# Kernel tuning notes

Measured on AMD Instinct MI355X. Metric: run time of the kernel, lower is better.

Reference implementation:

```python
"""Hybrid autoregressive decoder trunk with DEPTH interleaved layers.

Even layers use a short gated convolution mixer. Odd layers use a mixture of dilated sliding-window attentions. Every token-mixing sub-layer also carries 4 memory cross-attention heads. All head groups of a layer share one combined input projection and one output projection. Each layer is followed by a ConvFFN channel mixer. Every sub-layer is sandwich RMS-normalised, and the post-norm output is added to the residual.

Inputs:
  x          (BATCH, SEQ, D_MODEL) float32   residual stream
  mem        (BATCH, 256, D_MODEL) float32   fixed memory tokens
  positions  (BATCH, SEQ) int32              token positions for rotary
  plus learned parameters (see setup_inputs).
Output: (BATCH, SEQ, D_MODEL).
"""
import jax, jax.numpy as jnp
from jax import lax

D_MODEL = 4096
BATCH = 1
SEQ = 8192
DEPTH = 2

N_MIXERS = 2
HEAD_DIM = 128
N_GROUP_HEADS = D_MODEL // 256
GROUP_WIDTH = N_GROUP_HEADS * HEAD_DIM
DILATED_GROUPS = ((128, 1), (512, 4), (2048, 16))
BLOCK = 128
CONV_WIDTH = 3 * D_MODEL // 4
SHORT_CONV = 3
MEM_TOKENS = 256
MEM_HEADS = 4
MEM_HEAD_DIM = D_MODEL // 16
MEM_WIDTH = MEM_HEADS * MEM_HEAD_DIM
D_FF = 11008
ROPE_THETA = 10000.0
EPS = 1e-6
NEG_INF = -1e30


def rmsnorm(x, g):
    xf = x.astype(jnp.float32)
    y = xf * lax.rsqrt(jnp.mean(xf * xf, axis=-1, keepdims=True) + EPS)
    return (y * g.astype(jnp.float32)).astype(x.dtype)


def causal_dwconv3(u, w):
    up = jnp.pad(u, ((0, 0), (SHORT_CONV - 1, 0), (0, 0)))
    return w[0] * up[:, :-2] + w[1] * up[:, 1:-1] + w[2] * up[:, 2:]


def rope_tables(positions):
    half = HEAD_DIM // 2
    inv_freq = ROPE_THETA ** (-jnp.arange(half, dtype=jnp.float32) * 2.0 / HEAD_DIM)
    ang = positions.astype(jnp.float32)[..., None] * inv_freq
    return jnp.cos(ang)[:, :, None, None, :], jnp.sin(ang)[:, :, None, None, :]


def apply_rope(t, cos, sin):
    tf = t.astype(jnp.float32)
    t1, t2 = jnp.split(tf, 2, axis=-1)
    return jnp.concatenate([t1 * cos - t2 * sin, t2 * cos + t1 * sin], axis=-1).astype(t.dtype)


def memory_attend(q, mem_k, mem_v):
    B, S, _ = q.shape
    qh = q.reshape(B, S, MEM_HEADS, MEM_HEAD_DIM)
    s = jnp.einsum("bshe,bmhe->bhsm", qh, mem_k, preferred_element_type=jnp.float32) * (MEM_HEAD_DIM ** -0.5)
    p = jax.nn.softmax(s, axis=-1).astype(mem_v.dtype)
    o = jnp.einsum("bhsm,bmhe->bshe", p, mem_v)
    return o.reshape(B, S, MEM_WIDTH)


def dilated_window_attention(q, k, v, dilation, steps):
    """Causal dilated sliding window attention.

    Query t attends keys t, t-d, ..., t-steps*d. Keys are gathered by stride: the sequence is split into d residue classes t = m*d + r. Each class is a causal window of `steps` over m, swept in banded blocks (own block + previous block).

    q,k,v (B,S,H,Dh). Returns o (B,S,H,Dh) and log-sum-exp (B,S,H) in float32.
    """
    B, S, H, Dh = q.shape
    L = S // dilation
    nb = -(-L // BLOCK)
    Lp = nb * BLOCK

    def blocks(t):
        t = t.reshape(B, L, dilation, H, Dh)
        t = jnp.pad(t, ((0, 0), (0, Lp - L), (0, 0), (0, 0), (0, 0)))
        return t.reshape(B, nb, BLOCK, dilation, H, Dh)

    def with_prev(t):
        prev = jnp.pad(t, ((0, 0), (1, 0), (0, 0), (0, 0), (0, 0), (0, 0)))[:, :-1]
        return jnp.concatenate([prev, t], axis=2)

    qb = blocks(q)
    kw = with_prev(blocks(k))
    vw = with_prev(blocks(v))
    s = jnp.einsum("bnqrhe,bnkrhe->bnrhqk", qb, kw, preferred_element_type=jnp.float32) * (Dh ** -0.5)
    qi = jnp.arange(BLOCK)[:, None]
    ki = jnp.arange(2 * BLOCK)[None, :]
    back = BLOCK + qi - ki
    blk = jnp.arange(nb)[:, None, None]
    valid = (back >= 0) & (back <= steps) & ((blk > 0) | (ki >= BLOCK))
    s = jnp.where(valid[None, :, None, None], s, NEG_INF)
    m = jnp.max(s, axis=-1, keepdims=True)
    p = jnp.exp(s - m)
    den = jnp.sum(p, axis=-1, keepdims=True)
    o = jnp.einsum("bnrhqk,bnkrhe->bnqrhe", (p / den).astype(v.dtype), vw)
    lse = (m + jnp.log(den))[..., 0]
    o = o.reshape(B, Lp, dilation, H, Dh)[:, :L].reshape(B, S, H, Dh)
    lse = lse.transpose(0, 1, 4, 2, 3).reshape(B, Lp, dilation, H)[:, :L].reshape(B, S, H)
    return o, lse


def short_conv_mixer(xn, w_in, conv_w, w_out, mem_k, mem_v):
    h = xn @ w_in
    b_gate = h[..., :CONV_WIDTH]
    c_gate = h[..., CONV_WIDTH:2 * CONV_WIDTH]
    u = h[..., 2 * CONV_WIDTH:3 * CONV_WIDTH]
    q_mem = h[..., 3 * CONV_WIDTH:]
    y = b_gate * causal_dwconv3(c_gate * u, conv_w)
    y_mem = memory_attend(q_mem, mem_k, mem_v)
    return jnp.concatenate([y, y_mem], axis=-1) @ w_out


def dilated_attention_mixer(xn, w_in, w_out, cos, sin, mem_k, mem_v):
    B, S, _ = xn.shape
    n_self = len(DILATED_GROUPS) * 3 * GROUP_WIDTH
    h = xn @ w_in
    qkv = h[..., :n_self].reshape(B, S, len(DILATED_GROUPS), 3, N_GROUP_HEADS, HEAD_DIM)
    q = apply_rope(qkv[:, :, :, 0], cos, sin)
    k = apply_rope(qkv[:, :, :, 1], cos, sin)
    v = qkv[:, :, :, 2]
    outs, lses = [], []
    for g, (window, dilation) in enumerate(DILATED_GROUPS):
        o, lse = dilated_window_attention(q[:, :, g], k[:, :, g], v[:, :, g], dilation, window // dilation)
        outs.append(o)
        lses.append(lse)
    alpha = jax.nn.softmax(jnp.stack(lses, axis=0), axis=0)
    merged = jnp.sum(alpha[..., None] * jnp.stack(outs, axis=0).astype(jnp.float32), axis=0)
    merged = merged.astype(xn.dtype).reshape(B, S, GROUP_WIDTH)
    y_mem = memory_attend(h[..., n_self:], mem_k, mem_v)
    return jnp.concatenate([merged, y_mem], axis=-1) @ w_out


def conv_ffn(xn, w_gate, w_up, conv_w, w_down):
    g = causal_dwconv3(xn @ w_gate, conv_w)
    return (jax.nn.silu(g) * (xn @ w_up)) @ w_down


def setup_inputs(seed: int = 0) -> dict:
    key = jax.random.key(seed)
    ks = jax.random.split(key, 20)
    f32 = jnp.float32
    n_a = (DEPTH + 1) // 2
    n_b = DEPTH // 2

    def w(k, shape, fan_in):
        return jax.random.normal(k, shape, f32) * (fan_in ** -0.5)

    def gain(k, shape):
        return 1.0 + 0.02 * jax.random.normal(k, shape, f32)

    x = jax.random.normal(ks[0], (BATCH, SEQ, D_MODEL), f32)
    mem = jax.random.normal(ks[1], (BATCH, MEM_TOKENS, D_MODEL), f32)
    offset = jax.random.randint(ks[2], (BATCH, 1), 0, 4096, dtype=jnp.int32)
    positions = offset + jnp.arange(SEQ, dtype=jnp.int32)[None, :]
    n_attn_in = len(DILATED_GROUPS) * 3 * GROUP_WIDTH + MEM_WIDTH
    return {
        "x": x,
        "mem": mem,
        "positions": positions,
        "g_mem": gain(ks[3], (D_MODEL,)),
        "w_mem_kv": w(ks[4], (D_MODEL, 2 * MEM_WIDTH), D_MODEL),
        "g_mix_pre": gain(ks[5], (DEPTH, D_MODEL)),
        "g_mix_post": gain(ks[6], (DEPTH, D_MODEL)),
        "g_ffn_pre": gain(ks[7], (DEPTH, D_MODEL)),
        "g_ffn_post": gain(ks[8], (DEPTH, D_MODEL)),
        "w_conv_in": w(ks[9], (n_a, D_MODEL, 3 * CONV_WIDTH + MEM_WIDTH), D_MODEL),
        "conv_mix_w": w(ks[10], (n_a, SHORT_CONV, CONV_WIDTH), SHORT_CONV),
        "w_conv_out": w(ks[11], (n_a, CONV_WIDTH + MEM_WIDTH, D_MODEL), CONV_WIDTH + MEM_WIDTH),
        "w_attn_in": w(ks[12], (n_b, D_MODEL, n_attn_in), D_MODEL),
        "w_attn_out": w(ks[13], (n_b, GROUP_WIDTH + MEM_WIDTH, D_MODEL), GROUP_WIDTH + MEM_WIDTH),
        "w_ffn_gate": w(ks[14], (DEPTH, D_MODEL, D_FF), D_MODEL),
        "w_ffn_up": w(ks[15], (DEPTH, D_MODEL, D_FF), D_MODEL),
        "conv_ffn_w": w(ks[16], (DEPTH, SHORT_CONV, D_FF), SHORT_CONV),
        "w_ffn_down": w(ks[17], (DEPTH, D_FF, D_MODEL), D_FF),
    }


def reference(x, mem, positions, g_mem, w_mem_kv, g_mix_pre, g_mix_post, g_ffn_pre, g_ffn_post,
              w_conv_in, conv_mix_w, w_conv_out, w_attn_in, w_attn_out,
              w_ffn_gate, w_ffn_up, conv_ffn_w, w_ffn_down):
    B = x.shape[0]
    kv = (rmsnorm(mem, g_mem) @ w_mem_kv).reshape(B, mem.shape[1], 2, MEM_HEADS, MEM_HEAD_DIM)
    mem_k, mem_v = kv[:, :, 0], kv[:, :, 1]
    cos, sin = rope_tables(positions)
    for i in range(DEPTH):
        j = i // N_MIXERS
        xn = rmsnorm(x, g_mix_pre[i])
        if i % N_MIXERS == 0:
            y = short_conv_mixer(xn, w_conv_in[j], conv_mix_w[j], w_conv_out[j], mem_k, mem_v)
        else:
            y = dilated_attention_mixer(xn, w_attn_in[j], w_attn_out[j], cos, sin, mem_k, mem_v)
        x = x + rmsnorm(y, g_mix_post[i])
        xn = rmsnorm(x, g_ffn_pre[i])
        y = conv_ffn(xn, w_ffn_gate[i], w_ffn_up[i], conv_ffn_w[i], w_ffn_down[i])
        x = x + rmsnorm(y, g_ffn_post[i])
    return x
```

## Files before the change

kernel.hip:

```cpp
#include <hip/hip_runtime.h>
#include <cstdio>
#include <cstdint>

#define LAS __attribute__((address_space(3)))
#define GAS __attribute__((address_space(1)))
typedef unsigned short bf16_t;
typedef short bf16x8 __attribute__((ext_vector_type(8)));
typedef short s16x4 __attribute__((ext_vector_type(4)));
typedef float f32x4 __attribute__((ext_vector_type(4)));
typedef unsigned u32x4 __attribute__((ext_vector_type(4)));
typedef unsigned u32x2 __attribute__((ext_vector_type(2)));

constexpr int SEQ = 8192, DM = 4096, DFF = 11008, CW = 3072, MW = 1024, GW = 2048, NMEM = 256, NHEAD = 16, HDIM = 128;
constexpr int N_CI = 3 * CW + MW;
constexpr int N_AI = 9 * GW + MW;
constexpr int N_GU = 2 * DFF;
constexpr int K_CO = CW + MW;
constexpr int K_AO = GW + MW;
constexpr float EPS = 1e-6f;

#ifndef ONE_LAUNCH
#define ONE_LAUNCH 1
#endif
constexpr int NPHASE = 19;

constexpr size_t MiB = 1u << 20;
constexpr size_t WS_CTL = 0, CTL_ZERO_BYTES = 1 * MiB;
constexpr size_t WS_WKV = 1 * MiB;
constexpr size_t WS_WCI = WS_WKV + 16 * MiB;
constexpr size_t WS_WCO = WS_WCI + 80 * MiB;
constexpr size_t WS_WAI = WS_WCO + 32 * MiB;
constexpr size_t WS_WAO = WS_WAI + 152 * MiB;
constexpr size_t WS_WGU = WS_WAO + 24 * MiB;
constexpr size_t WS_WD  = WS_WGU + 2 * 172 * MiB;
constexpr size_t WS_XN  = WS_WD + 2 * 86 * MiB;
constexpr size_t WS_R   = WS_XN + 64 * MiB;
constexpr size_t WS_S   = WS_R + 344 * MiB;
constexpr size_t WS_MEMN = WS_S + 172 * MiB;
constexpr size_t WS_KV  = WS_MEMN + 2 * MiB;
constexpr size_t WS_COS = WS_KV + 1 * MiB;
constexpr size_t WS_SIN = WS_COS + 2 * MiB;
constexpr size_t WS_LSE = WS_SIN + 2 * MiB;
constexpr size_t WS_HALOG = WS_LSE + 2 * MiB;
constexpr size_t WS_FIRSTG = WS_HALOG + 3 * MiB;
constexpr size_t WS_FIRSTU = WS_FIRSTG + 3 * MiB;
constexpr size_t WS_XRES = WS_FIRSTU + 3 * MiB;
constexpr size_t WS_END = WS_XRES + 64 * MiB;
constexpr int CW_BAR = 4096;

constexpr int RING_BYTES = 131072;
constexpr int LDSCTL_OFF = 146432;
constexpr int LDS_BYTES = 147456;

__device__ __forceinline__ unsigned cvt_pk_bf16(float lo, float hi) { unsigned r; asm("v_cvt_pk_bf16_f32 %0, %1, %2" : "=v"(r) : "v"(lo), "v"(hi)); return r; }
__device__ __forceinline__ float bf_lo(unsigned w) { return __uint_as_float(w << 16); }
__device__ __forceinline__ float bf_hi(unsigned w) { return __uint_as_float(w & 0xffff0000u); }
__device__ __forceinline__ int fresh_lane() { int l; asm volatile("v_mbcnt_lo_u32_b32 %0, -1, 0\n\tv_mbcnt_hi_u32_b32 %0, -1, %0" : "=v"(l)); return l; }
__device__ __forceinline__ int fresh_tid() { int t = threadIdx.x; asm volatile("" : "+v"(t)); return t; }
__device__ __forceinline__ float wave_sum(float v) {
#pragma unroll
    for (int o = 1; o < 64; o <<= 1) v += __shfl_xor(v, o);
    return v;
}

__constant__ float INV_FREQ[64] = {
1.000000000e+00f, 8.659643531e-01f, 7.498942018e-01f, 6.493816376e-01f, 5.623413324e-01f, 4.869675338e-01f, 4.216965139e-01f, 3.651741147e-01f, 3.162277639e-01f, 2.738419771e-01f, 2.371373773e-01f, 2.053525001e-01f, 1.778279394e-01f, 1.539926529e-01f, 1.333521456e-01f, 1.154781953e-01f,
1.000000015e-01f, 8.659642935e-02f, 7.498942316e-02f, 6.493816525e-02f, 5.623413250e-02f, 4.869675264e-02f, 4.216964915e-02f, 3.651741147e-02f, 3.162277490e-02f, 2.738419548e-02f, 2.371373773e-02f, 2.053525113e-02f, 1.778279431e-02f, 1.539926510e-02f, 1.333521400e-02f, 1.154781971e-02f,
9.999999776e-03f, 8.659643121e-03f, 7.498942316e-03f, 6.493816152e-03f, 5.623413250e-03f, 4.869675264e-03f, 4.216964822e-03f, 3.651741194e-03f, 3.162277630e-03f, 2.738419687e-03f, 2.371373819e-03f, 2.053525066e-03f, 1.778279431e-03f, 1.539926510e-03f, 1.333521446e-03f, 1.154782018e-03f,
1.000000047e-03f, 8.659643354e-04f, 7.498941850e-04f, 6.493816036e-04f, 5.623413017e-04f, 4.869675322e-04f, 4.216965172e-04f, 3.651741135e-04f, 3.162277571e-04f, 2.738419571e-04f, 2.371373703e-04f, 2.053525095e-04f, 1.778279402e-04f, 1.539926598e-04f, 1.333521504e-04f, 1.154782003e-04f };

namespace pg8 {
constexpr int BM = 256, BK = 64, HALF = 128, HTB = HALF * BK * 2, STAGE_BYTES = 8 * HTB, NXCD = 8, WGM = 8;
__host__ __device__ __forceinline__ int lds_byte(int r, int c) { const int st = (r >> 4) * 2 + (c >> 5), rr = r & 15, cc = c & 31, ob = rr * 64 + cc * 2; return st * 1024 + (ob ^ (((ob >> 9) & 1) << 5)); }
__host__ __device__ __forceinline__ void stage_rc(int b, int& R, int& C) { const int st = b / 1024, sb = b % 1024, swz = sb ^ (((sb >> 9) & 1) << 5); R = (st >> 1) * 16 + swz / 64; C = (st & 1) * 32 + (swz % 64) / 2; }
__host__ __device__ __forceinline__ int perm32(int rho) { const int n = rho >> 4, i = rho & 15; return 8 * (i >> 2) + 4 * n + (i & 3); }

struct Unit { int pm, pn; };
struct SameTileOrder { int n;
    __device__ bool next(int i, Unit& u) const { if (i >= n) return false; u.pm = 0; u.pn = 0; return true; }
    __device__ __forceinline__ void a_ready(const Unit&) const {}
    __device__ __forceinline__ void done(const Unit&) const {} };
struct Gemm { const bf16_t* A; const bf16_t* Bt; int K, lda, ldb; };

struct StaticOrder {
    int nM, nN, nwg, G, c;
    __host__ __device__ void init(int M, int N, int G_, int c_) { nM = M / BM; nN = N / BM; nwg = nM * nN; G = G_; c = c_; }
    __host__ __device__ bool next(int i, Unit& u) const {
        const long L = (long)i * G + c; if (L >= nwg) return false;
        int wgid = (int)L; { const int q = nwg / NXCD, r = nwg % NXCD, xcd = wgid % NXCD, off = wgid / NXCD; wgid = (xcd < r ? xcd * (q + 1) : r * (q + 1) + (xcd - r) * q) + off; }
        const int nig = WGM * nN, gid = wgid / nig, fm = gid * WGM, gsz = (nM - fm) < WGM ? (nM - fm) : WGM;
        u.pm = fm + ((wgid % nig) % gsz); u.pn = (wgid % nig) / gsz; return true;
    }
    __device__ __forceinline__ void a_ready(const Unit&) const {}
    __device__ __forceinline__ void done(const Unit&) const {}
};

struct EpiStore {
    static constexpr bool PERM = true, AFTER_DRAIN = false;
    bf16_t* O; int ldc;
    __device__ __forceinline__ void operator()(const f32x4 (&acc)[2][2][4][2], const Unit& u, int wr, int wc, int fr, int fq) const {
        const int row0 = u.pm * BM + wr * 64 + fr, col0 = u.pn * BM + wc * 32 + 8 * fq;
#pragma unroll
        for (int ai = 0; ai < 2; ++ai)
#pragma unroll
            for (int m = 0; m < 4; ++m) { bf16_t* rowp = O + (size_t)(row0 + ai * HALF + m * 16) * ldc + col0;
#pragma unroll
                for (int bj = 0; bj < 2; ++bj) { const f32x4 v0 = acc[ai][bj][m][0], v1 = acc[ai][bj][m][1];
// ... 185 lines not shown
#pragma unroll
                    for (int n = 0; n < 2; ++n) acc[a][b][m][n] = (f32x4){0.f, 0.f, 0.f, 0.f};
        cur = nxt; cA = nA; cB = nB; ++ui;
        if constexpr (ALIGN_EPI) { if (wr == 1) PG8_BAR; }
    }
    PG8_WAIT_V(0);
    if constexpr (!ALIGN_EPI) { if (wr == 0) PG8_BAR; }
    PG8_BAR;
#undef PG8_SA
#undef PG8_SB
#undef PG8_STAGE
#undef PG8_LDA
#undef PG8_LDB
#undef PG8_MMA
#undef PG8_WAIT_V
#undef PG8_WAIT_L
#undef PG8_BAR
#undef PG8_SCHED
}
}

#define XB_TMO      128
#define XB_XCNT(j)  (256  + 64 * (j))
#define XB_XSUB(j)  (1280 + 64 * (j))
#define XB_XGEN(j)  (2304 + 64 * (j))
#define XB_TOP      3328
#define XB_TOPGEN   3392
#define XCD_BAR_WORDS 3456
#define XB_SPIN_CAP (1u << 18)
__device__ __forceinline__ unsigned xb_ld(unsigned* p)              { return __hip_atomic_load(p, __ATOMIC_RELAXED, __HIP_MEMORY_SCOPE_AGENT); }
__device__ __forceinline__ unsigned xb_add(unsigned* p, unsigned v) { return __hip_atomic_fetch_add(p, v, __ATOMIC_RELAXED, __HIP_MEMORY_SCOPE_AGENT); }
__device__ __forceinline__ unsigned xb_xcc_id() { return (unsigned)__builtin_amdgcn_s_getreg((3 << 11) | 20) & 0xFu; }
#define XB_SPIN(cond, bar) do { unsigned _sp = 0; while (cond) { __builtin_amdgcn_s_sleep(1); \
    if ((++_sp & 255u) == 0u) { if (xb_ld(&(bar)[XB_TMO])) break; if (_sp > XB_SPIN_CAP) { atomicAdd(&(bar)[XB_TMO], 1u); break; } } } } while (0)
struct XcdBarrier { unsigned* bar; unsigned x; volatile LAS unsigned* st; };
__device__ __forceinline__ XcdBarrier xcd_barrier_post(unsigned* bar, volatile LAS unsigned* st) {
    XcdBarrier b; b.bar = bar; b.x = xb_xcc_id(); b.st = st;
    if (threadIdx.x == 0) (void)xb_add(&bar[XB_XCNT(b.x)], 1u);
    return b;
}
__device__ __forceinline__ void xcd_barrier_complete(unsigned* bar, unsigned x, unsigned& nloc, unsigned& nx) {
    const unsigned G = gridDim.x * gridDim.y * gridDim.z;
    unsigned sum, cnt, mine, sp = 0u;
    for (;;) {
        sum = 0u; cnt = 0u; mine = 0u;
#pragma unroll
        for (unsigned j = 0; j < 16; ++j) { const unsigned c = xb_ld(&bar[XB_XCNT(j)]); sum += c; cnt += (c > 0u) ? 1u : 0u; mine = (j == x) ? c : mine; }
        if (sum == G) break;
        __builtin_amdgcn_s_sleep(1);
        if ((++sp & 255u) == 0u) { if (xb_ld(&bar[XB_TMO])) break; if (sp > XB_SPIN_CAP) { atomicAdd(&bar[XB_TMO], 1u); break; } }
    }
    nloc = mine > 0u ? mine : 1u; nx = cnt > 0u ? cnt : 1u;
}
__device__ __forceinline__ void xcd_barrier(const XcdBarrier& b) {
    asm volatile("s_waitcnt vmcnt(0)" ::: "memory");
    __syncthreads();
    if (threadIdx.x == 0) {
        unsigned* bar = b.bar;
        __builtin_amdgcn_s_waitcnt(0);
        unsigned nloc = b.st[0], nx = b.st[1];
        if (nloc == 0u) { xcd_barrier_complete(bar, b.x, nloc, nx); b.st[0] = nloc; b.st[1] = nx; }
        const unsigned old = xb_add(&bar[XB_XSUB(b.x)], 1u);
        const unsigned gen = old / nloc;
        if (old + 1u == (gen + 1u) * nloc) {
            __builtin_amdgcn_fence(__ATOMIC_RELEASE, "agent");
            asm volatile("s_waitcnt vmcnt(0)" ::: "memory");
            const unsigned og = xb_add(&bar[XB_TOP], 1u);
            const unsigned tg = og / nx;
            if (og + 1u == (tg + 1u) * nx) xb_add(&bar[XB_TOPGEN], 1u);
            else XB_SPIN(xb_ld(&bar[XB_TOPGEN]) == tg, bar);
            __builtin_amdgcn_fence(__ATOMIC_ACQUIRE, "agent");
            xb_add(&bar[XB_XGEN(b.x)], 1u);
            asm volatile("s_waitcnt vmcnt(0)" ::: "memory");
        } else {
            XB_SPIN(xb_ld(&bar[XB_XGEN(b.x)]) == gen, bar);
            __builtin_amdgcn_fence(__ATOMIC_ACQUIRE, "agent");
            asm volatile("s_waitcnt vmcnt(0)" ::: "memory");
        }
    }
    __syncthreads();
}

template <int MODE  >
__device__ __forceinline__ void cvt_matrix(const float* W, int K, int N, bf16_t* WT, int row_off, LAS float* scr, int gw, int ngw, int) {
    const int lane = fresh_lane();
    const int nblk = N / 32, nitems = (K / 64) * nblk;
    for (int item = gw; item < nitems; item += ngw) {
        const int kb = item / nblk, nb = item % nblk, k0 = 64 * kb, n0 = 32 * nb;
#pragma unroll 8
        for (int i = 0; i < 32; ++i) { const int kk = 2 * i + (lane >> 5); scr[kk * 33 + (lane & 31)] = W[(size_t)(k0 + kk) * N + n0 + (lane & 31)]; }
        asm volatile("s_waitcnt lgkmcnt(0)" ::: "memory");
        int d0 = n0;
        if (MODE == 1) { if (n0 < 9 * GW && (n0 % (3 * GW)) < 2 * GW) d0 = (n0 & ~0xC0) | ((n0 & 0x40) << 1) | ((n0 & 0x80) >> 1); }
        if (MODE == 2) d0 = (n0 >> 7) * 256 + (n0 & 127);
        if (MODE == 3) d0 = (n0 >> 7) * 256 + 128 + (n0 & 127);
        const int c = lane & 7;
#pragma unroll
        for (int j = 0; j < 4; ++j) { const int n = (lane >> 3) + 8 * j; const LAS float* s = scr + (8 * c) * 33 + n;
            u32x4 o; o.x = cvt_pk_bf16(s[0 * 33], s[1 * 33]); o.y = cvt_pk_bf16(s[2 * 33], s[3 * 33]); o.z = cvt_pk_bf16(s[4 * 33], s[5 * 33]); o.w = cvt_pk_bf16(s[6 * 33], s[7 * 33]);
            *(u32x4*)(WT + (size_t)(row_off + d0 + n) * K + k0 + 8 * c) = o; }
        asm volatile("s_waitcnt lgkmcnt(0)" ::: "memory");
    }
}
__device__ __forceinline__ void rms_row_to_bf16(const float* xrow, const float* g, bf16_t* orow, int) {
    const int lane = fresh_lane();
    const f32x4* xr = (const f32x4*)xrow + lane;
    f32x4 v[16]; float s = 0.f;
#pragma unroll
    for (int j = 0; j < 16; ++j) { v[j] = xr[64 * j]; s += (v[j].x * v[j].x + v[j].y * v[j].y) + (v[j].z * v[j].z + v[j].w * v[j].w); }
    const float rstd = 1.0f / sqrtf(wave_sum(s) * (1.f / DM) + EPS);
    const f32x4* gr = (const f32x4*)g + lane; u32x2* o8 = (u32x2*)orow + lane;
#pragma unroll
    for (int j = 0; j < 16; ++j) { const f32x4 gv = gr[64 * j]; u32x2 w; w.x = cvt_pk_bf16(v[j].x * rstd * gv.x, v[j].y * rstd * gv.y); w.y = cvt_pk_bf16(v[j].z * rstd * gv.z, v[j].w * rstd * gv.w); o8[64 * j] = w; }
}
template <bool SRC_F32, bool DST_F32, bool HAS_XN>
__device__ __forceinline__ void norm_res_row(const void* xsrc, const bf16_t* yrow, const float* gpost, const float* gpre, void* xout, bf16_t* xn) {
    const int lane = fresh_lane();
    const u32x2* yr = (const u32x2*)yrow + lane; f32x4 y[16]; float s = 0.f;
#pragma unroll
    for (int j = 0; j < 16; ++j) { const u32x2 w = yr[64 * j]; y[j] = (f32x4){bf_lo(w.x), bf_hi(w.x), bf_lo(w.y), bf_hi(w.y)}; s += (y[j].x * y[j].x + y[j].y * y[j].y) + (y[j].z * y[j].z + y[j].w * y[j].w); }
    const float rstd = 1.0f / sqrtf(wave_sum(s) * (1.f / DM) + EPS);
    const f32x4* gp = (const f32x4*)gpost + lane; float s2 = 0.f;
#pragma unroll
    for (int j = 0; j < 16; ++j) { f32x4 xv;
        if (SRC_F32) xv = ((const f32x4*)xsrc + lane)[64 * j]; else { const u32x2 w = ((const u32x2*)xsrc + lane)[64 * j]; xv = (f32x4){bf_lo(w.x), bf_hi(w.x), bf_lo(w.y), bf_hi(w.y)}; }
        const f32x4 gv = gp[64 * j]; y[j] = xv + y[j] * rstd * gv;
        if (DST_F32) ((f32x4*)xout + lane)[64 * j] = y[j];
        else { u32x2 w; w.x = cvt_pk_bf16(y[j].x, y[j].y); w.y = cvt_pk_bf16(y[j].z, y[j].w); ((u32x2*)xout + lane)[64 * j] = w; y[j] = (f32x4){bf_lo(w.x), bf_hi(w.x), bf_lo(w.y), bf_hi(w.y)}; }
        s2 += (y[j].x * y[j].x + y[j].y * y[j].y) + (y[j].z * y[j].z + y[j].w * y[j].w); }
    if (HAS_XN) {
        const float rstd2 = 1.0f / sqrtf(wave_sum(s2) * (1.f / DM) + EPS);
        const f32x4* gr = (const f32x4*)gpre + lane; u32x2* o8 = (u32x2*)xn + lane;
#pragma unroll
        for (int j = 0; j < 16; ++j) { const f32x4 gv = gr[64 * j]; u32x2 w; w.x = cvt_pk_bf16(y[j].x * rstd2 * gv.x, y[j].y * rstd2 * gv.y); w.y = cvt_pk_bf16(y[j].z * rstd2 * gv.z, y[j].w * rstd2 * gv.w); o8[64 * j] = w; }
    }
}
__device__ __forceinline__ void unpack8(const u32x4 w, float (&f)[8]) { f[0] = bf_lo(w.x); f[1] = bf_hi(w.x); f[2] = bf_lo(w.y); f[3] = bf_hi(w.y); f[4] = bf_lo(w.z); f[5] = bf_hi(w.z); f[6] = bf_lo(w.w); f[7] = bf_hi(w.w); }
__device__ __forceinline__ u32x4 pack8f(const float (&f)[8]) { u32x4 w; w.x = cvt_pk_bf16(f[0], f[1]); w.y = cvt_pk_bf16(f[2], f[3]); w.z = cvt_pk_bf16(f[4], f[5]); w.w = cvt_pk_bf16(f[6], f[7]); return w; }

__device__ __forceinline__ void conv_gate_phase(const bf16_t* H, const float* cw  , bf16_t* A2  , int gtid, int nthreads) {
    constexpr int RB = 32, NCG = CW / 8, NIT = (SEQ / RB) * NCG;
    asm volatile("" : "+v"(gtid));
    for (int it = gtid; it < NIT; it += nthreads) {
        const int cg = it % NCG, rb = it / NCG, c0 = cg * 8, t0 = rb * RB;
        float w0[8], w1[8], w2[8], m2[8], m1[8];
#pragma unroll
        for (int i = 0; i < 8; ++i) { w0[i] = cw[c0 + i]; w1[i] = cw[CW + c0 + i]; w2[i] = cw[2 * CW + c0 + i]; m2[i] = 0.f; m1[i] = 0.f; }
        if (t0 >= 2) {
            float a[8], b[8];
            unpack8(*(const u32x4*)(H + (size_t)(t0 - 2) * N_CI + CW + c0), a); unpack8(*(const u32x4*)(H + (size_t)(t0 - 2) * N_CI + 2 * CW + c0), b);
#pragma unroll
            for (int i = 0; i < 8; ++i) m2[i] = a[i] * b[i];
            unpack8(*(const u32x4*)(H + (size_t)(t0 - 1) * N_CI + CW + c0), a); unpack8(*(const u32x4*)(H + (size_t)(t0 - 1) * N_CI + 2 * CW + c0), b);
#pragma unroll
            for (int i = 0; i < 8; ++i) m1[i] = a[i] * b[i];
        }
#pragma unroll 4
        for (int r = 0; r < RB; ++r) {
            const bf16_t* hr = H + (size_t)(t0 + r) * N_CI + c0;
            float bg[8], cgt[8], uu[8], o[8];
            unpack8(*(const u32x4*)(hr), bg); unpack8(*(const u32x4*)(hr + CW), cgt); unpack8(*(const u32x4*)(hr + 2 * CW), uu);
#pragma unroll
            for (int i = 0; i < 8; ++i) { const float cu = cgt[i] * uu[i]; o[i] = bg[i] * (w0[i] * m2[i] + w1[i] * m1[i] + w2[i] * cu); m2[i] = m1[i]; m1[i] = cu; }
            *(u32x4*)(A2 + (size_t)(t0 + r) * K_CO + c0) = pack8f(o);
        }
    }
}
__device__ __forceinline__ void ffn_fix_phase(const float* HALOG, const float* FIRSTG, const float* FIRSTU, const float* cw, bf16_t* ACT, int gtid, int nthreads) {
    constexpr int NC4 = DFF / 4, NIT = 31 * NC4;
    asm volatile("" : "+v"(gtid));
    for (int it = gtid; it < NIT; it += nthreads) {
        const int pm = 1 + it / NC4, c = (it % NC4) * 4;
        const f32x4 gm2 = *(const f32x4*)(HALOG + (size_t)((pm - 1) * 2 + 0) * DFF + c), gm1 = *(const f32x4*)(HALOG + (size_t)((pm - 1) * 2 + 1) * DFF + c);
        const f32x4 g0 = *(const f32x4*)(FIRSTG + (size_t)(pm * 2 + 0) * DFF + c), g1 = *(const f32x4*)(FIRSTG + (size_t)(pm * 2 + 1) * DFF + c);
        const f32x4 u0 = *(const f32x4*)(FIRSTU + (size_t)(pm * 2 + 0) * DFF + c), u1 = *(const f32x4*)(FIRSTU + (size_t)(pm * 2 + 1) * DFF + c);
        const f32x4 w0 = *(const f32x4*)(cw + c), w1 = *(const f32x4*)(cw + DFF + c), w2 = *(const f32x4*)(cw + 2 * DFF + c);
        float o0[4], o1[4];
#pragma unroll
        for (int i = 0; i < 4; ++i) { const float a = w0[i] * gm2[i] + w1[i] * gm1[i] + w2[i] * g0[i], b = w0[i] * gm1[i] + w1[i] * g0[i] + w2[i] * g1[i];
            o0[i] = a / (1.0f + __expf(-a)) * u0[i]; o1[i] = b / (1.0f + __expf(-b)) * u1[i]; }
        u32x2 w; w.x = cvt_pk_bf16(o0[0], o0[1]); w.y = cvt_pk_bf16(o0[2], o0[3]); *(u32x2*)(ACT + (size_t)(256 * pm) * DFF + c) = w;
        w.x = cvt_pk_bf16(o1[0], o1[1]); w.y = cvt_pk_bf16(o1[2], o1[3]); *(u32x2*)(ACT + (size_t)(256 * pm + 1) * DFF + c) = w;
    }
// ... 159 lines not shown
        const int o0 = cc * 32 * 256, o1 = (2 * cc + 1 < NT) ? o0 + 16 * 256 : o0;
#pragma unroll
        for (int d4 = 0; d4 < NDT; d4 += 4) {
            s16x4 a0, a1, a2, a3, b0, b1, b2, b3;
            if (cc == 0) { TRRD(a0, va[d4 + 0], 0 * 8192); TRRD(b0, va[d4 + 0], 0 * 8192 + 4096); TRRD(a1, va[d4 + 1], 0 * 8192); TRRD(b1, va[d4 + 1], 0 * 8192 + 4096); TRRD(a2, va[d4 + 2], 0 * 8192); TRRD(b2, va[d4 + 2], 0 * 8192 + 4096); TRRD(a3, va[d4 + 3], 0 * 8192); TRRD(b3, va[d4 + 3], 0 * 8192 + 4096); }
            if (cc == 1) { TRRD(a0, va[d4 + 0], 1 * 8192); TRRD(b0, va[d4 + 0], 1 * 8192 + 4096); TRRD(a1, va[d4 + 1], 1 * 8192); TRRD(b1, va[d4 + 1], 1 * 8192 + 4096); TRRD(a2, va[d4 + 2], 1 * 8192); TRRD(b2, va[d4 + 2], 1 * 8192 + 4096); TRRD(a3, va[d4 + 3], 1 * 8192); TRRD(b3, va[d4 + 3], 1 * 8192 + 4096); }
            if (cc == 2) { TRRD(a0, va[d4 + 0], 2 * 8192); TRRD(b0, va[d4 + 0], 2 * 8192 + 4096); TRRD(a1, va[d4 + 1], 2 * 8192); TRRD(b1, va[d4 + 1], 2 * 8192 + 4096); TRRD(a2, va[d4 + 2], 2 * 8192); TRRD(b2, va[d4 + 2], 2 * 8192 + 4096); TRRD(a3, va[d4 + 3], 2 * 8192); TRRD(b3, va[d4 + 3], 2 * 8192 + 4096); }
            if (cc == 3) { TRRD(a0, va[d4 + 0], 3 * 8192); TRRD(b0, va[d4 + 0], 3 * 8192 + 4096); TRRD(a1, va[d4 + 1], 3 * 8192); TRRD(b1, va[d4 + 1], 3 * 8192 + 4096); TRRD(a2, va[d4 + 2], 3 * 8192); TRRD(b2, va[d4 + 2], 3 * 8192 + 4096); TRRD(a3, va[d4 + 3], 3 * 8192); TRRD(b3, va[d4 + 3], 3 * 8192 + 4096); }
            if (cc == 4) { TRRD(a0, va[d4 + 0], 4 * 8192); TRRD(b0, va[d4 + 0], 4 * 8192); TRRD(a1, va[d4 + 1], 4 * 8192); TRRD(b1, va[d4 + 1], 4 * 8192); TRRD(a2, va[d4 + 2], 4 * 8192); TRRD(b2, va[d4 + 2], 4 * 8192); TRRD(a3, va[d4 + 3], 4 * 8192); TRRD(b3, va[d4 + 3], 4 * 8192); }
            (void)o0; (void)o1;
            asm volatile("s_waitcnt lgkmcnt(0)" ::: "memory"); __builtin_amdgcn_sched_barrier(0);
            o[d4 + 0] = __builtin_amdgcn_mfma_f32_16x16x32_bf16((bf16x8){a0[0], a0[1], a0[2], a0[3], b0[0], b0[1], b0[2], b0[3]}, pf[cc], o[d4 + 0], 0, 0, 0);
            o[d4 + 1] = __builtin_amdgcn_mfma_f32_16x16x32_bf16((bf16x8){a1[0], a1[1], a1[2], a1[3], b1[0], b1[1], b1[2], b1[3]}, pf[cc], o[d4 + 1], 0, 0, 0);
            o[d4 + 2] = __builtin_amdgcn_mfma_f32_16x16x32_bf16((bf16x8){a2[0], a2[1], a2[2], a2[3], b2[0], b2[1], b2[2], b2[3]}, pf[cc], o[d4 + 2], 0, 0, 0);
            o[d4 + 3] = __builtin_amdgcn_mfma_f32_16x16x32_bf16((bf16x8){a3[0], a3[1], a3[2], a3[3], b3[0], b3[1], b3[2], b3[3]}, pf[cc], o[d4 + 3], 0, 0, 0);
        }
    }
#undef TRRD
    bf16_t* orow = Os + (size_t)qi * HDIM + 4 * g4;
#pragma unroll
    for (int dt = 0; dt < NDT; ++dt) { u32x2 wv; wv.x = cvt_pk_bf16(o[dt][0] * inv, o[dt][1] * inv); wv.y = cvt_pk_bf16(o[dt][2] * inv, o[dt][3] * inv); *(u32x2*)(orow + 16 * dt) = wv; }
    if (g4 == 0) lsep[qi] = mx * scale + __logf(sum);
}

struct Args {
    const float* x; const float* mem; const int* pos; const float* g_mem; const float* w_mem_kv; const float* g_mix_pre; const float* g_mix_post; const float* g_ffn_pre; const float* g_ffn_post;
    const float* w_conv_in; const float* conv_mix_w; const float* w_conv_out; const float* w_attn_in; const float* w_attn_out; const float* w_ffn_gate; const float* w_ffn_up; const float* conv_ffn_w; const float* w_ffn_down;
    float* out; unsigned char* ws; int ph_lo, ph_hi;
};

__global__ void __launch_bounds__(512, 2) fwd_kernel(Args a) {
    extern __shared__ __attribute__((aligned(16))) unsigned char lds_raw[];
    LAS unsigned char* lds = (LAS unsigned char*)lds_raw;
    volatile LAS unsigned* MISC = (volatile LAS unsigned*)(lds + LDSCTL_OFF);
    const int tid = threadIdx.x, lane = tid & 63, wave = __builtin_amdgcn_readfirstlane(tid >> 6);
    const int G = gridDim.x, bx = blockIdx.x;
    const int gtid = bx * 512 + tid, nthreads = G * 512, gw = bx * 8 + wave, ngw = G * 8;
    unsigned char* ws = a.ws;
    unsigned* ctl = (unsigned*)(ws + WS_CTL);
    bf16_t* WKV = (bf16_t*)(ws + WS_WKV); bf16_t* WCI = (bf16_t*)(ws + WS_WCI); bf16_t* WCO = (bf16_t*)(ws + WS_WCO); bf16_t* WAI = (bf16_t*)(ws + WS_WAI); bf16_t* WAO = (bf16_t*)(ws + WS_WAO);
    bf16_t* WGU = (bf16_t*)(ws + WS_WGU); bf16_t* WD = (bf16_t*)(ws + WS_WD);
    bf16_t* XN = (bf16_t*)(ws + WS_XN); bf16_t* H = (bf16_t*)(ws + WS_R); bf16_t* GU = (bf16_t*)(ws + WS_R); bf16_t* Y = (bf16_t*)(ws + WS_R);
    bf16_t* QKVL = (bf16_t*)(ws + WS_R); bf16_t* QM = (bf16_t*)(ws + WS_R + 288 * MiB);
    bf16_t* ACT = (bf16_t*)(ws + WS_S); bf16_t* A2 = (bf16_t*)(ws + WS_S); bf16_t* OG = (bf16_t*)(ws + WS_S + 64 * MiB);
    bf16_t* MEMN = (bf16_t*)(ws + WS_MEMN); bf16_t* KV = (bf16_t*)(ws + WS_KV); float* COS = (float*)(ws + WS_COS); float* SIN = (float*)(ws + WS_SIN); float* LSE = (float*)(ws + WS_LSE);
    bf16_t* XRES = (bf16_t*)(ws + WS_XRES);
    float* HALOG = (float*)(ws + WS_HALOG); float* FIRSTG = (float*)(ws + WS_FIRSTG); float* FIRSTU = (float*)(ws + WS_FIRSTU);

    for (int u = tid; u < (LDS_BYTES - LDSCTL_OFF) / 4; u += 512) ((LAS unsigned*)(lds + LDSCTL_OFF))[u] = 0u;
    __syncthreads();
    XcdBarrier bar; bar.bar = ctl + CW_BAR; bar.x = 0; bar.st = nullptr;
    if (ONE_LAUNCH) bar = xcd_barrier_post(ctl + CW_BAR, MISC + 8);
    const int lo = a.ph_lo, hi = a.ph_hi;
#define IN(k) (lo <= (k) && (k) < hi)
#define SEAM(k) do { if (IN(k) && IN((k) + 1)) xcd_barrier(bar); } while (0)
    constexpr size_t SZ_GU = (size_t)N_GU * DM, SZ_D = (size_t)DM * DFF;

    if (IN(0)) {
        LAS float* scr = (LAS float*)(lds + wave * 16384);
        cvt_matrix<0>(a.w_mem_kv, DM, 2 * MW, WKV, 0, scr, gw, ngw, lane);
        for (int m = gw; m < NMEM; m += ngw) rms_row_to_bf16(a.mem + (size_t)m * DM, a.g_mem, MEMN + (size_t)m * DM, lane);
        for (int m = gw; m < SEQ; m += ngw) rms_row_to_bf16(a.x + (size_t)m * DM, a.g_mix_pre, XN + (size_t)m * DM, lane);
        for (int idx = gtid; idx < SEQ * 64; idx += nthreads) { const int t = idx >> 6, i = idx & 63;
            const float ang = (float)a.pos[t] * INV_FREQ[i];
            const double kq = rint((double)ang * 0.15915494309189535); double r = fma(-kq, 6.283185307179586, (double)ang); r = fma(-kq, 2.4492935982947064e-16, r);
            const float rf = (float)r; COS[idx] = cosf(rf); SIN[idx] = sinf(rf); }
    }
    SEAM(0);
    if (IN(1)) {
        if (bx < 8) {
            pg8::Gemm g{MEMN, WKV, DM, DM, DM}; pg8::StaticOrder S; S.init(NMEM, 2 * MW, 8, bx);
            pg8::EpiStore E{KV, 2 * MW};
            pg8::gemm_phase<pg8::EpiStore, pg8::StaticOrder, true>(lds, g, S, E);
        } else {
            LAS float* scr = (LAS float*)(lds + wave * 16384);
            const int cw_ = (bx - 8) * 8 + wave, ncw = (G - 8) * 8;
            cvt_matrix<0>(a.w_conv_in, DM, N_CI, WCI, 0, scr, cw_, ncw, lane);
            cvt_matrix<0>(a.w_conv_out, K_CO, DM, WCO, 0, scr, cw_, ncw, lane);
            cvt_matrix<2>(a.w_ffn_gate, DM, DFF, WGU, 0, scr, cw_, ncw, lane);
            cvt_matrix<3>(a.w_ffn_up, DM, DFF, WGU, 0, scr, cw_, ncw, lane);
            cvt_matrix<0>(a.w_ffn_down, DFF, DM, WD, 0, scr, cw_, ncw, lane);
            cvt_matrix<1>(a.w_attn_in, DM, N_AI, WAI, 0, scr, cw_, ncw, lane);
            cvt_matrix<0>(a.w_attn_out, K_AO, DM, WAO, 0, scr, cw_, ncw, lane);
            cvt_matrix<2>(a.w_ffn_gate + SZ_D, DM, DFF, WGU + SZ_GU, 0, scr, cw_, ncw, lane);
            cvt_matrix<3>(a.w_ffn_up + SZ_D, DM, DFF, WGU + SZ_GU, 0, scr, cw_, ncw, lane);
            cvt_matrix<0>(a.w_ffn_down + SZ_D, DFF, DM, WD + SZ_D, 0, scr, cw_, ncw, lane);
        }
    }
    SEAM(1);
    if (IN(2)) {
        pg8::Gemm g{XN, WCI, DM, DM, DM}; pg8::StaticOrder S; S.init(SEQ, N_CI, G, bx);
        pg8::EpiStore E{H, N_CI};
        pg8::gemm_phase<pg8::EpiStore, pg8::StaticOrder, true>(lds, g, S, E);
    }
    SEAM(2);
    if (IN(3)) {
        for (int u = bx; u < 4 * (SEQ / 128); u += G) { const int hd = u / (SEQ / 128), qb = u % (SEQ / 128);
            attn_unit<256, 16, false>(lds, H + (size_t)(128 * qb) * N_CI + 3 * CW + 256 * hd, N_CI, KV + 256 * hd, KV + MW + 256 * hd, 2 * MW, 0,
                                      A2 + (size_t)(128 * qb) * K_CO + CW + 256 * hd, K_CO, nullptr, 0.0625f); }
        conv_gate_phase(H, a.conv_mix_w, A2, gtid, nthreads);
    }
    SEAM(3);
    if (IN(4)) {
        pg8::Gemm g{A2, WCO, K_CO, K_CO, K_CO}; pg8::StaticOrder S; S.init(SEQ, DM, G, bx);
        pg8::EpiStore E{Y, DM};
        pg8::gemm_phase<pg8::EpiStore, pg8::StaticOrder, true>(lds, g, S, E);
    }
    SEAM(4);
    if (IN(5)) { for (int m = gw; m < SEQ; m += ngw) norm_res_row<true, false, true>(a.x + (size_t)m * DM, Y + (size_t)m * DM, a.g_mix_post, a.g_ffn_pre, XRES + (size_t)m * DM, XN + (size_t)m * DM); }
    SEAM(5);
    if (IN(6)) {
        pg8::Gemm g{XN, WGU, DM, DM, DM}; pg8::StaticOrder S; S.init(SEQ, N_GU, G, bx);
        pg8::EpiFfn E{ACT, a.conv_ffn_w, HALOG, FIRSTG, FIRSTU, lds + RING_BYTES};
        pg8::gemm_phase<pg8::EpiFfn, pg8::StaticOrder, true>(lds, g, S, E);
    }
    SEAM(6);
    if (IN(7)) ffn_fix_phase(HALOG, FIRSTG, FIRSTU, a.conv_ffn_w, ACT, gtid, nthreads);
    SEAM(7);
    if (IN(8)) {
        pg8::Gemm g{ACT, WD, DFF, DFF, DFF}; pg8::StaticOrder S; S.init(SEQ, DM, G, bx);
        pg8::EpiStore E{Y, DM};
        pg8::gemm_phase<pg8::EpiStore, pg8::StaticOrder, true>(lds, g, S, E);
    }
    SEAM(8);
    if (IN(9)) { for (int m = gw; m < SEQ; m += ngw) norm_res_row<false, false, true>(XRES + (size_t)m * DM, Y + (size_t)m * DM, a.g_ffn_post, a.g_mix_pre + DM, XRES + (size_t)m * DM, XN + (size_t)m * DM); }
    SEAM(9);
    if (IN(10)) {
        pg8::Gemm g{XN, WAI, DM, DM, DM}; pg8::StaticOrder S; S.init(SEQ, N_AI, G, bx);
        pg8::EpiQKV E{QKVL, QM, COS, SIN};
        pg8::gemm_phase<pg8::EpiQKV, pg8::StaticOrder, true>(lds, g, S, E);
    }
    SEAM(10);
    if (IN(11)) {
        const int per = (3 * 16 * 64 + G - 1) / G;
        for (int k = 0; k < per; ++k) {
            const int u = bx * per + k; if (u >= 3 * 16 * 64) break;
            const int grp = u >> 10, rem = u & 1023, hd = rem >> 6, blk = rem & 63;
            const int dsh = 2 * grp, nbr = 64 >> dsh, r = blk / nbr, nb = blk % nbr;
            const size_t rowq = (size_t)r * (SEQ >> dsh) + 128 * nb;
            const bf16_t* qs = QKVL + ((size_t)((grp * 3 + 0) * NHEAD + hd) * SEQ + rowq) * HDIM;
            const bf16_t* ks = QKVL + ((size_t)((grp * 3 + 1) * NHEAD + hd) * SEQ + rowq) * HDIM - 128 * HDIM;
            const bf16_t* vs = QKVL + ((size_t)((grp * 3 + 2) * NHEAD + hd) * SEQ + rowq) * HDIM - 128 * HDIM;
            attn_dil_unit(lds, qs, ks, vs, nb == 0 ? 128 : 0, OG + ((size_t)(grp * NHEAD + hd) * SEQ + rowq) * HDIM, LSE + (size_t)(grp * NHEAD + hd) * SEQ + rowq, 0.08838834764831845f);
        }
        for (int u = bx; u < 4 * (SEQ / 128); u += G) { const int hd = u / (SEQ / 128), qb = u % (SEQ / 128);
            attn_unit<256, 16, false>(lds, QM + (size_t)(128 * qb) * MW + 256 * hd, MW, KV + 256 * hd, KV + MW + 256 * hd, 2 * MW, 0,
                                      A2 + (size_t)(128 * qb) * K_AO + GW + 256 * hd, K_AO, nullptr, 0.0625f); }
    }
    SEAM(11);
    if (IN(12)) merge_phase(OG, LSE, A2, gtid, nthreads);
    SEAM(12);
    if (IN(13)) {
        pg8::Gemm g{A2, WAO, K_AO, K_AO, K_AO}; pg8::StaticOrder S; S.init(SEQ, DM, G, bx);
        pg8::EpiStore E{Y, DM};
        pg8::gemm_phase<pg8::EpiStore, pg8::StaticOrder, true>(lds, g, S, E);
    }
    SEAM(13);
    if (IN(14)) { for (int m = gw; m < SEQ; m += ngw) norm_res_row<false, false, true>(XRES + (size_t)m * DM, Y + (size_t)m * DM, a.g_mix_post + DM, a.g_ffn_pre + DM, XRES + (size_t)m * DM, XN + (size_t)m * DM); }
    SEAM(14);
    if (IN(15)) {
        pg8::Gemm g{XN, WGU + SZ_GU, DM, DM, DM}; pg8::StaticOrder S; S.init(SEQ, N_GU, G, bx);
        pg8::EpiFfn E{ACT, a.conv_ffn_w + 3 * DFF, HALOG, FIRSTG, FIRSTU, lds + RING_BYTES};
        pg8::gemm_phase<pg8::EpiFfn, pg8::StaticOrder, true>(lds, g, S, E);
    }
    SEAM(15);
    if (IN(16)) ffn_fix_phase(HALOG, FIRSTG, FIRSTU, a.conv_ffn_w + 3 * DFF, ACT, gtid, nthreads);
    SEAM(16);
    if (IN(17)) {
        pg8::Gemm g{ACT, WD + SZ_D, DFF, DFF, DFF}; pg8::StaticOrder S; S.init(SEQ, DM, G, bx);
        pg8::EpiStore E{Y, DM};
        pg8::gemm_phase<pg8::EpiStore, pg8::StaticOrder, true>(lds, g, S, E);
    }
    SEAM(17);
    if (IN(18)) { for (int m = gw; m < SEQ; m += ngw) norm_res_row<false, true, false>(XRES + (size_t)m * DM, Y + (size_t)m * DM, a.g_ffn_post + DM, nullptr, a.out + (size_t)m * DM, nullptr); }

#ifdef PROBE
    xcd_barrier(bar);
#if PROBE == 1
    { LAS float* scr = (LAS float*)(lds + wave * 16384);
      if (bx >= 8) { const int cw_ = (bx - 8) * 8 + wave, ncw = (G - 8) * 8;
            cvt_matrix<0>(a.w_conv_in, DM, N_CI, WCI, 0, scr, cw_, ncw, lane);
            cvt_matrix<0>(a.w_conv_out, K_CO, DM, WCO, 0, scr, cw_, ncw, lane);
            cvt_matrix<2>(a.w_ffn_gate, DM, DFF, WGU, 0, scr, cw_, ncw, lane);
            cvt_matrix<3>(a.w_ffn_up, DM, DFF, WGU, 0, scr, cw_, ncw, lane);
            cvt_matrix<0>(a.w_ffn_down, DFF, DM, WD, 0, scr, cw_, ncw, lane);
            cvt_matrix<1>(a.w_attn_in, DM, N_AI, WAI, 0, scr, cw_, ncw, lane);
            cvt_matrix<0>(a.w_attn_out, K_AO, DM, WAO, 0, scr, cw_, ncw, lane);
            cvt_matrix<2>(a.w_ffn_gate + SZ_D, DM, DFF, WGU + SZ_GU, 0, scr, cw_, ncw, lane);
            cvt_matrix<3>(a.w_ffn_up + SZ_D, DM, DFF, WGU + SZ_GU, 0, scr, cw_, ncw, lane);
            cvt_matrix<0>(a.w_ffn_down + SZ_D, DFF, DM, WD + SZ_D, 0, scr, cw_, ncw, lane); } }
#elif PROBE == 8
    { pg8::Gemm g{ACT, WD, DFF, DFF, DFF}; pg8::StaticOrder S; S.init(SEQ, DM, G, bx);
      pg8::EpiStore E{Y, DM};
      pg8::gemm_phase<pg8::EpiStore, pg8::StaticOrder, true>(lds, g, S, E); }
#elif PROBE == 4
    { pg8::Gemm g{A2, WCO, K_CO, K_CO, K_CO}; pg8::StaticOrder S; S.init(SEQ, DM, G, bx);
      pg8::EpiStore E{Y, DM};
      pg8::gemm_phase<pg8::EpiStore, pg8::StaticOrder, true>(lds, g, S, E); }
#elif PROBE == 40
    { pg8::Gemm g{A2, WCO, K_CO, K_CO, K_CO}; pg8::SameTileOrder S; S.n = 2;
      pg8::EpiStore E{Y, DM};
      pg8::gemm_phase<pg8::EpiStore, pg8::SameTileOrder, true>(lds, g, S, E); }
#elif PROBE == 6
    { pg8::Gemm g{XN, WGU, DM, DM, DM}; pg8::StaticOrder S; S.init(SEQ, N_GU, G, bx);
      pg8::EpiFfn E{ACT, a.conv_ffn_w, HALOG, FIRSTG, FIRSTU, lds + RING_BYTES};
      pg8::gemm_phase<pg8::EpiFfn, pg8::StaticOrder, true>(lds, g, S, E); }
#elif PROBE == 5
    { float* scratch_x = (float*)(ws + WS_S);
      for (int m = gw; m < SEQ; m += ngw) norm_res_row<true, true, true>(a.x + (size_t)m * DM, Y + (size_t)m * DM, a.g_mix_post, a.g_ffn_pre, scratch_x + (size_t)m * DM, XN + (size_t)m * DM); }
#elif PROBE == 3
    { for (int u = bx; u < 4 * (SEQ / 128); u += G) { const int hd = u / (SEQ / 128), qb = u % (SEQ / 128);
            attn_unit<256, 16, false>(lds, H + (size_t)(128 * qb) * N_CI + 3 * CW + 256 * hd, N_CI, KV + 256 * hd, KV + MW + 256 * hd, 2 * MW, 0,
                                      A2 + (size_t)(128 * qb) * K_CO + CW + 256 * hd, K_CO, nullptr, 0.0625f); }
        conv_gate_phase(H, a.conv_mix_w, A2, gtid, nthreads); }
#endif
#endif
#undef IN
#undef SEAM
}

extern "C" void kernel_launch(void* const* d_in, const int* in_sizes, int n_in, void* d_out, int out_size, void* d_ws, size_t ws_size, hipStream_t stream) {
    static int grid = 0;
    if (grid == 0) {
        if (n_in != 18 || in_sizes[0] != SEQ * DM || out_size != SEQ * DM || ws_size < WS_END) { fprintf(stderr, "kernel_launch: unexpected shapes (n_in %d, in0 %d, out %d, ws %zu < %zu?)\n", n_in, n_in > 0 ? in_sizes[0] : -1, out_size, ws_size, (size_t)WS_END); grid = -1; return; }
        int dev = 0, cus = 0;
        if (hipGetDevice(&dev) != hipSuccess || hipDeviceGetAttribute(&cus, hipDeviceAttributeMultiprocessorCount, dev) != hipSuccess) { grid = -1; return; }
        if (hipFuncSetAttribute((const void*)fwd_kernel, hipFuncAttributeMaxDynamicSharedMemorySize, LDS_BYTES) != hipSuccess) { fprintf(stderr, "kernel_launch: hipFuncSetAttribute failed\n"); grid = -1; return; }
        int per_cu = 0;
        if (hipOccupancyMaxActiveBlocksPerMultiprocessor(&per_cu, (const void*)fwd_kernel, 512, LDS_BYTES) != hipSuccess || per_cu < 1) fprintf(stderr, "kernel_launch: occupancy query says %d\n", per_cu);
        (void)hipGetLastError();
        grid = cus;
        if (grid < 16) { fprintf(stderr, "kernel_launch: needs >= 16 CUs\n"); grid = -1; return; }
    }
    if (grid < 0) return;
    (void)hipMemsetAsync((char*)d_ws + WS_CTL, 0, CTL_ZERO_BYTES, stream);
    Args a{};
    a.x = (const float*)d_in[0]; a.mem = (const float*)d_in[1]; a.pos = (const int*)d_in[2]; a.g_mem = (const float*)d_in[3]; a.w_mem_kv = (const float*)d_in[4];
    a.g_mix_pre = (const float*)d_in[5]; a.g_mix_post = (const float*)d_in[6]; a.g_ffn_pre = (const float*)d_in[7]; a.g_ffn_post = (const float*)d_in[8];
    a.w_conv_in = (const float*)d_in[9]; a.conv_mix_w = (const float*)d_in[10]; a.w_conv_out = (const float*)d_in[11]; a.w_attn_in = (const float*)d_in[12]; a.w_attn_out = (const float*)d_in[13];
    a.w_ffn_gate = (const float*)d_in[14]; a.w_ffn_up = (const float*)d_in[15]; a.conv_ffn_w = (const float*)d_in[16]; a.w_ffn_down = (const float*)d_in[17];
    a.out = (float*)d_out; a.ws = (unsigned char*)d_ws;
#if ONE_LAUNCH
    a.ph_lo = 0; a.ph_hi = NPHASE;
    hipLaunchKernelGGL(fwd_kernel, dim3(grid), dim3(512), LDS_BYTES, stream, a);
#else
    for (int p = 0; p < NPHASE; ++p) { a.ph_lo = p; a.ph_hi = p + 1; hipLaunchKernelGGL(fwd_kernel, dim3(grid), dim3(512), LDS_BYTES, stream, a); }
// ... 3 lines not shown
```

Before: 6.567 ms.

## Defer layer-1 FFN weight conversion into tail of earlier GEMM phases

Layer-1 FFN weight conversion is split by K-block range. Part of it moves out of the up-front conversion phase and into the tail of later GEMM phases, run by the high-index blocks after their GEMM tiles finish. This shortens the front-loaded conversion phase and fills idle time from load imbalance at phase ends. A new converter variant prefetches the next tile into registers and uses LDS transpose reads (ds_read_b64_tr_b16), at the cost of extra register pressure and possible contention with GEMM blocks still running.

After: 6.524 ms. Within noise of the previous version (-0.7%).

```diff
diff --git a/kernel.hip b/kernel.hip
--- a/kernel.hip
+++ b/kernel.hip
@@ -23,6 +23,13 @@
 #define ONE_LAUNCH 1
 #endif
 constexpr int NPHASE = 19;
+#ifndef DEFER
+#define DEFER 1
+#endif
+constexpr int D6_WD1_HI = DEFER ? 48 : 0;
+constexpr int D15_WD1_HI = DEFER ? 96 : 0;
+constexpr int D10_UP1_HI = 0;
+constexpr int D10_GATE1 = DEFER ? 64 : 0;
 
 constexpr size_t MiB = 1u << 20;
 constexpr size_t WS_CTL = 0, CTL_ZERO_BYTES = 1 * MiB;
@@ -374,11 +381,12 @@
 }
 
 template <int MODE  >
-__device__ __forceinline__ void cvt_matrix(const float* W, int K, int N, bf16_t* WT, int row_off, LAS float* scr, int gw, int ngw, int) {
+__device__ __forceinline__ void cvt_matrix(const float* W, int K, int N, bf16_t* WT, int row_off, LAS float* scr, int gw, int ngw, int, int kb_lo = 0, int kb_hi = -1) {
     const int lane = fresh_lane();
-    const int nblk = N / 32, nitems = (K / 64) * nblk;
+    if (kb_hi < 0) kb_hi = K / 64;
+    const int nblk = N / 32, nitems = (kb_hi - kb_lo) * nblk;
     for (int item = gw; item < nitems; item += ngw) {
-        const int kb = item / nblk, nb = item % nblk, k0 = 64 * kb, n0 = 32 * nb;
+        const int kb = kb_lo + item / nblk, nb = item % nblk, k0 = 64 * kb, n0 = 32 * nb;
 #pragma unroll 8
         for (int i = 0; i < 32; ++i) { const int kk = 2 * i + (lane >> 5); scr[kk * 33 + (lane & 31)] = W[(size_t)(k0 + kk) * N + n0 + (lane & 31)]; }
         asm volatile("s_waitcnt lgkmcnt(0)" ::: "memory");
@@ -391,6 +399,44 @@
         for (int j = 0; j < 4; ++j) { const int n = (lane >> 3) + 8 * j; const LAS float* s = scr + (8 * c) * 33 + n;
             u32x4 o; o.x = cvt_pk_bf16(s[0 * 33], s[1 * 33]); o.y = cvt_pk_bf16(s[2 * 33], s[3 * 33]); o.z = cvt_pk_bf16(s[4 * 33], s[5 * 33]); o.w = cvt_pk_bf16(s[6 * 33], s[7 * 33]);
             *(u32x4*)(WT + (size_t)(row_off + d0 + n) * K + k0 + 8 * c) = o; }
+        asm volatile("s_waitcnt lgkmcnt(0)" ::: "memory");
+    }
+}
+template <int MODE>
+__device__ __forceinline__ void cvt_matrix2(const float* W, int K, int N, bf16_t* WT, LAS unsigned char* scr, int gw, int ngw, int kb_lo, int kb_hi) {
+    constexpr int P = 144;
+    const int lane = fresh_lane(), l16 = lane & 15, g4 = lane >> 4, q = l16 >> 2, p = l16 & 3;
+    const int nblk = N / 64, nitems = (kb_hi - kb_lo) * nblk;
+    const unsigned tra = (unsigned)(size_t)scr + (unsigned)((8 * g4 + q) * P + p * 8);
+    if (gw >= nitems) return;
+    f32x4 vn[16];
+    { const int kb = kb_lo + gw / nblk, nb = gw % nblk; const float* src = W + (size_t)(64 * kb + g4) * N + 64 * nb + l16 * 4;
+#pragma unroll
+      for (int i = 0; i < 16; ++i) vn[i] = *(const f32x4*)(src + (size_t)(4 * i) * N); }
+    for (int item = gw; item < nitems; item += ngw) {
+        const int kb = kb_lo + item / nblk, nb = item % nblk, k0 = 64 * kb, n0 = 64 * nb;
+        f32x4 v[16];
+#pragma unroll
+        for (int i = 0; i < 16; ++i) v[i] = vn[i];
+        if (item + ngw < nitems) {
+            const int it2 = item + ngw, kb2 = kb_lo + it2 / nblk, nb2 = it2 % nblk; const float* src = W + (size_t)(64 * kb2 + g4) * N + 64 * nb2 + l16 * 4;
+#pragma unroll
+            for (int i = 0; i < 16; ++i) vn[i] = *(const f32x4*)(src + (size_t)(4 * i) * N);
+        }
+#pragma unroll
+        for (int i = 0; i < 16; ++i) { u32x2 w; w.x = cvt_pk_bf16(v[i].x, v[i].y); w.y = cvt_pk_bf16(v[i].z, v[i].w); *(LAS u32x2*)(scr + (4 * i + g4) * P + l16 * 8) = w; }
+        asm volatile("s_waitcnt lgkmcnt(0)" ::: "memory");
+        int d0 = n0;
+        if (MODE == 1) { if (n0 < 9 * GW && (n0 % (3 * GW)) < 2 * GW) d0 = (n0 & ~0xC0) | ((n0 & 0x40) << 1) | ((n0 & 0x80) >> 1); }
+        if (MODE == 2) d0 = (n0 >> 7) * 256 + (n0 & 127);
+        if (MODE == 3) d0 = (n0 >> 7) * 256 + 128 + (n0 & 127);
+        bf16_t* dst = WT + (size_t)(d0 + l16) * K + k0 + 8 * g4;
+#define TRRD(dst_, off) asm volatile("ds_read_b64_tr_b16 %0, %1 offset:%2" : "=&v"(dst_) : "v"(tra), "i"(off) : "memory")
+#define CVT_OUT(nbk, h) do { s16x4 lo_, hi_; TRRD(lo_, (32 * (h)) * P + (nbk) * 32); TRRD(hi_, (32 * (h) + 4) * P + (nbk) * 32); asm volatile("s_waitcnt lgkmcnt(0)" ::: "memory"); \
+        *(bf16x8*)(dst + (size_t)(16 * (nbk)) * K + 32 * (h)) = (bf16x8){lo_[0], lo_[1], lo_[2], lo_[3], hi_[0], hi_[1], hi_[2], hi_[3]}; } while (0)
+        CVT_OUT(0, 0); CVT_OUT(0, 1); CVT_OUT(1, 0); CVT_OUT(1, 1); CVT_OUT(2, 0); CVT_OUT(2, 1); CVT_OUT(3, 0); CVT_OUT(3, 1);
+#undef CVT_OUT
+#undef TRRD
         asm volatile("s_waitcnt lgkmcnt(0)" ::: "memory");
     }
 }
@@ -716,9 +762,9 @@
             cvt_matrix<0>(a.w_ffn_down, DFF, DM, WD, 0, scr, cw_, ncw, lane);
             cvt_matrix<1>(a.w_attn_in, DM, N_AI, WAI, 0, scr, cw_, ncw, lane);
             cvt_matrix<0>(a.w_attn_out, K_AO, DM, WAO, 0, scr, cw_, ncw, lane);
-            cvt_matrix<2>(a.w_ffn_gate + SZ_D, DM, DFF, WGU + SZ_GU, 0, scr, cw_, ncw, lane);
-            cvt_matrix<3>(a.w_ffn_up + SZ_D, DM, DFF, WGU + SZ_GU, 0, scr, cw_, ncw, lane);
-            cvt_matrix<0>(a.w_ffn_down + SZ_D, DFF, DM, WD + SZ_D, 0, scr, cw_, ncw, lane);
+            cvt_matrix<2>(a.w_ffn_gate + SZ_D, DM, DFF, WGU + SZ_GU, 0, scr, cw_, ncw, lane, D10_GATE1, 64);
+            cvt_matrix<3>(a.w_ffn_up + SZ_D, DM, DFF, WGU + SZ_GU, 0, scr, cw_, ncw, lane, D10_UP1_HI, 64);
+            cvt_matrix<0>(a.w_ffn_down + SZ_D, DFF, DM, WD + SZ_D, 0, scr, cw_, ncw, lane, D15_WD1_HI, 172);
         }
     }
     SEAM(1);
@@ -747,6 +793,7 @@
         pg8::Gemm g{XN, WGU, DM, DM, DM}; pg8::StaticOrder S; S.init(SEQ, N_GU, G, bx);
         pg8::EpiFfn E{ACT, a.conv_ffn_w, HALOG, FIRSTG, FIRSTU, lds + RING_BYTES};
         pg8::gemm_phase<pg8::EpiFfn, pg8::StaticOrder, true>(lds, g, S, E);
+        if (DEFER && bx >= 192) cvt_matrix2<0>(a.w_ffn_down + SZ_D, DFF, DM, WD + SZ_D, lds + wave * 9216, (bx - 192) * 8 + wave, (G - 192) * 8, 0, D6_WD1_HI);
     }
     SEAM(6);
     if (IN(7)) ffn_fix_phase(HALOG, FIRSTG, FIRSTU, a.conv_ffn_w, ACT, gtid, nthreads);
@@ -763,6 +810,8 @@
         pg8::Gemm g{XN, WAI, DM, DM, DM}; pg8::StaticOrder S; S.init(SEQ, N_AI, G, bx);
         pg8::EpiQKV E{QKVL, QM, COS, SIN};
         pg8::gemm_phase<pg8::EpiQKV, pg8::StaticOrder, true>(lds, g, S, E);
+        if (DEFER && bx >= 128) { cvt_matrix2<2>(a.w_ffn_gate + SZ_D, DM, DFF, WGU + SZ_GU, lds + wave * 9216, (bx - 128) * 8 + wave, (G - 128) * 8, 0, D10_GATE1);
+                                  cvt_matrix2<3>(a.w_ffn_up + SZ_D, DM, DFF, WGU + SZ_GU, lds + wave * 9216, (bx - 128) * 8 + wave, (G - 128) * 8, 0, D10_UP1_HI); }
     }
     SEAM(10);
     if (IN(11)) {
@@ -796,6 +845,7 @@
         pg8::Gemm g{XN, WGU + SZ_GU, DM, DM, DM}; pg8::StaticOrder S; S.init(SEQ, N_GU, G, bx);
         pg8::EpiFfn E{ACT, a.conv_ffn_w + 3 * DFF, HALOG, FIRSTG, FIRSTU, lds + RING_BYTES};
         pg8::gemm_phase<pg8::EpiFfn, pg8::StaticOrder, true>(lds, g, S, E);
+        if (DEFER && bx >= 192) cvt_matrix2<0>(a.w_ffn_down + SZ_D, DFF, DM, WD + SZ_D, lds + wave * 9216, (bx - 192) * 8 + wave, (G - 192) * 8, D6_WD1_HI, D15_WD1_HI);
     }
     SEAM(15);
     if (IN(16)) ffn_fix_phase(HALOG, FIRSTG, FIRSTU, a.conv_ffn_w + 3 * DFF, ACT, gtid, nthreads);
```
